# Kernel tuning notes

Hardware: AMD Instinct MI355X
Metric: run time of the kernel (lower is better)

## Reference

```python
"""Hybrid parallel-branch decoder trunk (2 layers).

Each layer:  x += W_out( sum_n sigmoid(G_n h) * (y_n P_n) ),  h = RMSNorm(x)
  with four causal token mixers y_n run in parallel on the same h, all fed by
  ONE combined input projection of h whose columns are partitioned among
  (A) chunked gMLP spatial gating, (B) DSA-style indexer-selected sparse attention,
  (C) chunkwise-parallel mLSTM, (D) gated short convolution, plus the branch gates;
  then x += W_down(relu(W_up RMSNorm(x))^2).
Input  x: (BATCH, SEQ, D_MODEL) float32; per-layer parameters are stacked on a
leading DEPTH axis.  Output: (BATCH, SEQ, D_MODEL).
"""
import jax, jax.numpy as jnp
from jax import lax
import numpy as np

D_MODEL = 1024
BATCH = 4
SEQ = 4096
DEPTH = 2

N_BRANCH = 4
BRANCH_W = 256
SGU_GROUPS = 4
SGU_GD = BRANCH_W // SGU_GROUPS
SGU_CHUNK = 128
ATT_HEADS = 4
ATT_HD = 64
IDX_HEADS = 8
IDX_HD = 64
TOPK_MAX = 256
QBLOCK = 128
ROPE_THETA = 10000.0
MLSTM_HEADS = 4
MLSTM_HD = 64
MLSTM_CHUNK = 128
CONV_WIDTH = 3
D_FF = 4 * D_MODEL
EPS = 1e-6

SPLIT_SIZES = (
    BRANCH_W, BRANCH_W,
    ATT_HEADS * ATT_HD, ATT_HEADS * ATT_HD, ATT_HEADS * ATT_HD,
    IDX_HEADS * IDX_HD, IDX_HD, IDX_HEADS,
    MLSTM_HEADS * MLSTM_HD, MLSTM_HEADS * MLSTM_HD, MLSTM_HEADS * MLSTM_HD, MLSTM_HEADS * MLSTM_HD,
    MLSTM_HEADS, MLSTM_HEADS,
    BRANCH_W, BRANCH_W, BRANCH_W,
    N_BRANCH * D_MODEL,
)
IN_W = sum(SPLIT_SIZES)


def rms_norm(x, g):
    xf = x.astype(jnp.float32)
    y = xf * lax.rsqrt(jnp.mean(xf * xf, axis=-1, keepdims=True) + EPS)
    return (y * g.astype(jnp.float32)).astype(x.dtype)


def layer_norm_nobias(x, g):
    xf = x.astype(jnp.float32)
    mu = jnp.mean(xf, axis=-1, keepdims=True)
    var = jnp.mean(jnp.square(xf - mu), axis=-1, keepdims=True)
    return ((xf - mu) * lax.rsqrt(var + EPS) * g.astype(jnp.float32)).astype(x.dtype)


def rotary(x, pos):
    d = x.shape[-1]
    half = d // 2
    inv = jnp.float32(ROPE_THETA) ** (-jnp.arange(half, dtype=jnp.float32) * 2.0 / d)
    ang = pos.astype(jnp.float32)[:, None] * inv[None, :]
    cos = jnp.cos(ang)[None, :, None, :]
    sin = jnp.sin(ang)[None, :, None, :]
    xf = x.astype(jnp.float32)
    x1, x2 = xf[..., :half], xf[..., half:]
    return jnp.concatenate([x1 * cos - x2 * sin, x2 * cos + x1 * sin], axis=-1).astype(x.dtype)


def sgu_mix(u, v, norm_g, w_s, b_s):
    bn, s, w = v.shape
    v = rms_norm(v, norm_g).reshape(bn, s // SGU_CHUNK, SGU_CHUNK, SGU_GROUPS, SGU_GD)
    mask = jnp.tril(jnp.ones((SGU_CHUNK, SGU_CHUNK), dtype=w_s.dtype))
    mixed = jnp.einsum('gts,bcsgd->bctgd', w_s * mask, v) + b_s.T[:, :, None]
    return u * mixed.reshape(bn, s, w)


def dsa_attention(q, k, v, q_idx, k_idx, w_idx):
    bn, s = q.shape[:2]
    n_sel = min(TOPK_MAX, s // 4)
    nb = s // QBLOCK
    kpos = jnp.arange(s)

    def to_blocks(a):
        return jnp.moveaxis(a.reshape((bn, nb, QBLOCK) + a.shape[2:]), 1, 0)

    def one_block(args):
        blk, qb, qib, wb = args
        tpos = blk * QBLOCK + jnp.arange(QBLOCK)
        rel = jax.nn.relu(jnp.einsum('bqhd,bsd->bqhs', qib, k_idx).astype(jnp.float32) * (IDX_HD ** -0.5))
        score = jnp.einsum('bqh,bqhs->bqs', wb.astype(jnp.float32) * (IDX_HEADS ** -0.5), rel)
        causal = kpos[None, :] <= tpos[:, None]
        score = jnp.where(causal[None], score, -jnp.inf)
        _, idx = lax.top_k(score, n_sel)
        valid = idx <= tpos[None, :, None]
        ks = jax.vmap(lambda a, i: a[i])(k, idx)
        vs = jax.vmap(lambda a, i: a[i])(v, idx)
        logits = jnp.einsum('bqhd,bqkhd->bhqk', qb, ks).astype(jnp.float32) * (ATT_HD ** -0.5)
        logits = jnp.where(valid[:, None], logits, -jnp.inf)
        p = jax.nn.softmax(logits, axis=-1).astype(vs.dtype)
        return jnp.einsum('bhqk,bqkhd->bqhd', p, vs)

    out = lax.map(one_block, (jnp.arange(nb), to_blocks(q), to_blocks(q_idx), to_blocks(w_idx)))
    return jnp.moveaxis(out, 0, 1).reshape(bn, s, -1)


def mlstm_chunkwise(q, k, v, i_pre, f_pre):
    bn, s, nh, d = q.shape
    nc = s // MLSTM_CHUNK
    L = MLSTM_CHUNK

    def chunks(a):
        a = a.astype(jnp.float32).reshape((bn, nc, L) + a.shape[2:])
        return jnp.moveaxis(a, (1, 3), (0, 2))

    xs = (chunks(q), chunks(k * (d ** -0.5)), chunks(v), chunks(i_pre), chunks(f_pre))
    tril = jnp.tril(jnp.ones((L, L), dtype=bool))

    def step(carry, inp):
        c_st, n_st, m_st = carry
        qc, kc, vc, ig, fg = inp
        b = jnp.cumsum(jax.nn.log_sigmoid(fg), axis=-1)
        dmat = jnp.where(tril, b[..., :, None] - b[..., None, :] + ig[..., None, :], -jnp.inf)
        inter = b + m_st[..., None]
        mj = jnp.maximum(inter, jnp.max(dmat, axis=-1))
        a = jnp.exp(dmat - mj[..., None]) * jnp.einsum('bhjd,bhsd->bhjs', qc, kc)
        w_inter = jnp.exp(inter - mj)
        num = w_inter[..., None] * jnp.einsum('bhjd,bhde->bhje', qc, c_st) + jnp.einsum('bhjs,bhse->bhje', a, vc)
        den = w_inter * jnp.einsum('bhjd,bhd->bhj', qc, n_st) + jnp.sum(a, axis=-1)
        h = num / jnp.maximum(jnp.abs(den), jnp.exp(-mj))[..., None]
        b_last = b[..., -1]
        m_new = mj[..., -1]
        wk = jnp.exp(b_last[..., None] - b + ig - m_new[..., None])
        decay = jnp.exp(b_last + m_st - m_new)
        c_new = decay[..., None, None] * c_st + jnp.einsum('bhs,bhsd,bhse->bhde', wk, kc, vc)
        n_new = decay[..., None] * n_st + jnp.einsum('bhs,bhsd->bhd', wk, kc)
        return (c_new, n_new, m_new), h

    init = (jnp.zeros((bn, nh, d, d), jnp.float32), jnp.zeros((bn, nh, d), jnp.float32),
            jnp.zeros((bn, nh), jnp.float32))
    _, hs = lax.scan(step, init, xs)
    return jnp.moveaxis(hs, (0, 2), (1, 3)).reshape(bn, s, nh, d)


def short_conv(b_gate, c_gate, x_in, w):
    z = c_gate * x_in
    y = lax.conv_general_dilated(z, w[:, None, :], window_strides=(1,), padding=[(CONV_WIDTH - 1, 0)],
                                 dimension_numbers=('NWC', 'WIO', 'NWC'), feature_group_count=z.shape[-1])
    return b_gate * y


def hybrid_mixer(h, pos, w_in, sgu_norm, sgu_w, sgu_b, q_norm, k_norm, kidx_norm,
                 i_bias, f_bias, mlstm_norm, conv_w, w_branch, w_out):
    bn, s, _ = h.shape
    proj = h @ w_in
    offsets = np.cumsum(SPLIT_SIZES)[:-1].tolist()
    (a_u, a_v, b_q, b_k, b_v, b_qi, b_ki, b_wi, c_q, c_k, c_v, c_o, c_i, c_f,
     d_b, d_c, d_x, g) = jnp.split(proj, offsets, axis=-1)

    def heads(a, nh):
        return a.reshape(bn, s, nh, -1)

    y_a = sgu_mix(jax.nn.gelu(a_u), jax.nn.gelu(a_v), sgu_norm, sgu_w, sgu_b)
    q = rotary(rms_norm(heads(b_q, ATT_HEADS), q_norm), pos)
    k = rotary(rms_norm(heads(b_k, ATT_HEADS), k_norm), pos)
    v = heads(b_v, ATT_HEADS)
    qi = rotary(heads(b_qi, IDX_HEADS), pos)
    ki = rotary(layer_norm_nobias(b_ki, kidx_norm)[:, :, None, :], pos)[:, :, 0, :]
    y_b = dsa_attention(q, k, v, qi, ki, b_wi)
    hc = mlstm_chunkwise(heads(c_q, MLSTM_HEADS), heads(c_k, MLSTM_HEADS), heads(c_v, MLSTM_HEADS),
                         c_i + i_bias, c_f + f_bias).astype(h.dtype)
    hc = rms_norm(hc, mlstm_norm.reshape(MLSTM_HEADS, MLSTM_HD)).reshape(bn, s, -1)
    y_c = jax.nn.sigmoid(c_o) * hc
    y_d = short_conv(d_b, d_c, d_x, conv_w)
    gates = jax.nn.sigmoid(g.reshape(bn, s, N_BRANCH, D_MODEL))
    merged = gates[:, :, 0] * (y_a @ w_branch[0])
    merged = merged + gates[:, :, 1] * (y_b @ w_branch[1])
    merged = merged + gates[:, :, 2] * (y_c @ w_branch[2])
    merged = merged + gates[:, :, 3] * (y_d @ w_branch[3])
    return merged @ w_out


def squared_relu_mlp(h, w_up, w_down):
    return jnp.square(jax.nn.relu(h @ w_up)) @ w_down


def setup_inputs(seed: int = 0) -> dict:
    key = jax.random.key(seed)
    ks = jax.random.split(key, 20)
    f32 = jnp.float32

    def nrm(k, shape, scale):
        return jax.random.normal(k, shape, f32) * scale

    def gain(k, shape):
        return 1.0 + 0.02 * jax.random.normal(k, shape, f32)

    f_bias = jnp.linspace(3.0, 6.0, MLSTM_HEADS, dtype=f32)[None, :] + 0.1 * jax.random.normal(ks[11], (DEPTH, MLSTM_HEADS), f32)
    return {
        "x": nrm(ks[0], (BATCH, SEQ, D_MODEL), 1.0),
        "ln_mix": gain(ks[1], (DEPTH, D_MODEL)),
        "w_in": nrm(ks[2], (DEPTH, D_MODEL, IN_W), D_MODEL ** -0.5),
        "sgu_norm": gain(ks[3], (DEPTH, BRANCH_W)),
        "sgu_w": nrm(ks[4], (DEPTH, SGU_GROUPS, SGU_CHUNK, SGU_CHUNK), SGU_CHUNK ** -0.5),
        "sgu_b": gain(ks[5], (DEPTH, SGU_GROUPS, SGU_CHUNK)),
        "q_norm": gain(ks[6], (DEPTH, ATT_HD)),
        "k_norm": gain(ks[7], (DEPTH, ATT_HD)),
        "kidx_norm": gain(ks[8], (DEPTH, IDX_HD)),
        "mlstm_i_bias": nrm(ks[10], (DEPTH, MLSTM_HEADS), 0.1),
        "mlstm_f_bias": f_bias,
        "mlstm_norm": gain(ks[12], (DEPTH, MLSTM_HEADS * MLSTM_HD)),
        "conv_w": nrm(ks[13], (DEPTH, CONV_WIDTH, BRANCH_W), CONV_WIDTH ** -0.5),
        "w_branch": nrm(ks[14], (DEPTH, N_BRANCH, BRANCH_W, D_MODEL), BRANCH_W ** -0.5),
        "w_out": nrm(ks[15], (DEPTH, D_MODEL, D_MODEL), D_MODEL ** -0.5),
        "ln_mlp": gain(ks[16], (DEPTH, D_MODEL)),
        "w_up": nrm(ks[17], (DEPTH, D_MODEL, D_FF), D_MODEL ** -0.5),
        "w_down": nrm(ks[18], (DEPTH, D_FF, D_MODEL), D_FF ** -0.5),
    }


def reference(x, ln_mix, w_in, sgu_norm, sgu_w, sgu_b, q_norm, k_norm, kidx_norm,
              mlstm_i_bias, mlstm_f_bias, mlstm_norm, conv_w, w_branch, w_out,
              ln_mlp, w_up, w_down):
    pos = jnp.arange(x.shape[1], dtype=jnp.int32)
    for l in range(DEPTH):
        h = rms_norm(x, ln_mix[l])
        x = x + hybrid_mixer(h, pos, w_in[l], sgu_norm[l], sgu_w[l], sgu_b[l], q_norm[l], k_norm[l],
                             kidx_norm[l], mlstm_i_bias[l], mlstm_f_bias[l], mlstm_norm[l],
                             conv_w[l], w_branch[l], w_out[l])
        h = rms_norm(x, ln_mlp[l])
        x = x + squared_relu_mlp(h, w_up[l], w_down[l])
    return x
```

## Files before the change

kernel.hip:

```cpp
#define MK_MULTI 0
#include <hip/hip_runtime.h>
#include <hip/hip_cooperative_groups.h>
#include <cstdio>
#include <cstdint>
namespace cg = cooperative_groups;

#define LAS __attribute__((address_space(3)))
typedef unsigned short bf16_t;
typedef short bf16x8 __attribute__((ext_vector_type(8)));
typedef float f32x4 __attribute__((ext_vector_type(4)));
typedef float f32x2 __attribute__((ext_vector_type(2)));
typedef unsigned u32x4 __attribute__((ext_vector_type(4)));
typedef unsigned u32x2 __attribute__((ext_vector_type(2)));

constexpr int D = 1024, NB = 4, S = 4096, M = NB * S, DEPTH = 2, FF = 4096, INW = 7760;
constexpr int O_AU = 0, O_AV = 256, O_BQ = 512, O_BK = 768, O_BV = 1024, O_QI = 1280, O_KI = 1792, O_WI = 1856,
              O_CQ = 1864, O_CK = 2120, O_CV = 2376, O_CO = 2632, O_CI = 2888, O_CF = 2892, O_DB = 2896, O_DC = 3152, O_DX = 3408, O_G = 3664;
constexpr int PW = 3840;
constexpr int P_AU = 0, P_AV = 256, P_Q = 512, P_K = 768, P_V = 1024, P_QI = 1280, P_CQ = 1792, P_CK = 2048, P_CV = 2304, P_CO = 2560,
              P_DB = 2816, P_DC = 3072, P_DX = 3328, P_KI = 3584;
constexpr float EPS = 1e-6f;
constexpr int NWAVES = 8, NT = 512;

constexpr size_t MiB = 1u << 20;
// ... 204 lines not shown
                    for (int n = 0; n < 2; ++n) { x1[n] = acc[ai][0][m][n] * rs; x2[n] = acc[ai][1][m][n] * rs; }
                    if (mode == 2) {
                        float s = 0.f;
#pragma unroll
                        for (int n = 0; n < 2; ++n) s += (x1[n][0] + x1[n][1]) + (x1[n][2] + x1[n][3]) + (x2[n][0] + x2[n][1]) + (x2[n][2] + x2[n][3]);
                        s += __shfl_xor(s, 16); s += __shfl_xor(s, 32); const float mu = s * (1.f / 64.f);
#pragma unroll
                        for (int n = 0; n < 2; ++n) { x1[n] = x1[n] - mu; x2[n] = x2[n] - mu; }
                    }
                    if (mode) {
                        float q = 0.f;
#pragma unroll
                        for (int n = 0; n < 2; ++n) { const f32x4 a = x1[n] * x1[n], b = x2[n] * x2[n]; q += (a[0] + a[1]) + (a[2] + a[3]) + (b[0] + b[1]) + (b[2] + b[3]); }
                        q += __shfl_xor(q, 16); q += __shfl_xor(q, 32); const float rr = rsqrtf(q * (1.f / 64.f) + EPS);
#pragma unroll
                        for (int n = 0; n < 2; ++n) { x1[n] = x1[n] * rr * g1[n]; x2[n] = x2[n] * rr * g2[n]; }
                    }
                    f32x4 o1[2], o2[2];
#pragma unroll
                    for (int n = 0; n < 2; ++n) { const f32x4 c = *(const f32x4*)(cs + (size_t)pos * 32 + 8 * fq + 4 * n), s = *(const f32x4*)(sn + (size_t)pos * 32 + 8 * fq + 4 * n);
                        o1[n] = x1[n] * c - x2[n] * s; o2[n] = x2[n] * c + x1[n] * s; }
                    bf16_t* op = P + (size_t)row * PW + 256 * T + 64 * wc + 8 * fq;
                    *(u32x4*)op = pack8(o1[0], o1[1]); *(u32x4*)(op + 32) = pack8(o2[0], o2[1]);
                    if (T == 14) { bf16_t* kp = KI + (size_t)row * 64 + 8 * fq; *(u32x4*)kp = pack8(o1[0], o1[1]); *(u32x4*)(kp + 32) = pack8(o2[0], o2[1]); }
                }
            return;
        }
        const int act = (T <= 1) ? 1 : 0; const float sc = (T == 8) ? 0.125f : 1.0f;
#pragma unroll
        for (int ai = 0; ai < 2; ++ai)
#pragma unroll
            for (int m = 0; m < 4; ++m) {
                const int row = row0 + ai * 128 + m * 16; const float rs = row_scale(ssq, row) * sc;
                bf16_t* op = P + (size_t)row * PW + 256 * T + 32 * wc + 8 * fq; float qv = 0.f;
#pragma unroll
                for (int bj = 0; bj < 2; ++bj) { f32x4 v0 = acc[ai][bj][m][0] * rs, v1 = acc[ai][bj][m][1] * rs;
                    if (act) {
#pragma unroll
                        for (int e = 0; e < 4; ++e) { v0[e] = gelu_tanh_f(v0[e]); v1[e] = gelu_tanh_f(v1[e]); }
                        const f32x4 a2 = v0 * v0, b2 = v1 * v1; qv += ((a2[0] + a2[1]) + (a2[2] + a2[3])) + ((b2[0] + b2[1]) + (b2[2] + b2[3])); }
                    *(u32x4*)(op + bj * 128) = pack8(v0, v1);
                    if (T == 4 || T == 9) { bf16_t* vp = (T == 4 ? VT : CVT) + ((size_t)((row >> 12) * 256 + bj * 128 + 32 * wc + 8 * fq)) * S + (row & (S - 1));
#pragma unroll
                        for (int e = 0; e < 4; ++e) { vp[(size_t)e * S] = (bf16_t)f2bf(v0[e]); vp[(size_t)(4 + e) * S] = (bf16_t)f2bf(v1[e]); } } }
                if (T == 1) { qv += __shfl_xor(qv, 16); qv += __shfl_xor(qv, 32); if (fq == 0) ssqv[(size_t)row * 4 + wc] = qv; }
            }
    }
};

struct EpiPlain {
    static constexpr bool PERM = true;
    bf16_t* O; int ldc; int zcols;
    __device__ __forceinline__ void operator()(const Acc& acc, const Unit& u, int wr, int wc, int fr, int fq) const {
        const int row0 = u.pm * 256 + wr * 64 + fr; const int col0 = u.z * zcols + u.pn * 256 + 32 * wc + 8 * fq;
#pragma unroll
        for (int ai = 0; ai < 2; ++ai)
#pragma unroll
            for (int m = 0; m < 4; ++m) { bf16_t* op = O + (size_t)(row0 + ai * 128 + m * 16) * ldc + col0;
#pragma unroll
                for (int bj = 0; bj < 2; ++bj) *(u32x4*)(op + bj * 128) = pack8(acc[ai][bj][m][0], acc[ai][bj][m][1]); }
    }
};

struct EpiGate {
    static constexpr bool PERM = true;
    bf16_t* MG; const bf16_t* BR; const float* ssq;
    __device__ __forceinline__ void operator()(const Acc& acc, const Unit& u, int wr, int wc, int fr, int fq) const {
        const int row0 = u.pm * 256 + wr * 64 + fr; const int ch0 = u.pn * 64 + 16 * wc + 4 * fq;
#pragma unroll
        for (int ai = 0; ai < 2; ++ai)
#pragma unroll
            for (int m = 0; m < 4; ++m) {
                const int row = row0 + ai * 128 + m * 16; const float rs = row_scale(ssq, row);
                const bf16_t* bp = BR + (size_t)row * 4096 + ch0; f32x4 o = (f32x4){0.f, 0.f, 0.f, 0.f};
#pragma unroll
                for (int bj = 0; bj < 2; ++bj)
#pragma unroll
                    for (int n = 0; n < 2; ++n) { const u32x2 w = *(const u32x2*)(bp + (2 * bj + n) * 1024); const f32x4 a = acc[ai][bj][m][n] * rs;
                        o[0] += sigmoid_f(a[0]) * lo_bf(w.x); o[1] += sigmoid_f(a[1]) * hi_bf(w.x); o[2] += sigmoid_f(a[2]) * lo_bf(w.y); o[3] += sigmoid_f(a[3]) * hi_bf(w.y); }
                u32x2 ow; ow.x = cvt_pk_bf16(o[0], o[1]); ow.y = cvt_pk_bf16(o[2], o[3]);
                *(u32x2*)(MG + (size_t)row * 1024 + ch0) = ow;
            }
    }
};

struct EpiResid {
    static constexpr bool PERM = true;
    const float* resf; bf16_t* X; float* outf; float* ssq;
    __device__ __forceinline__ void operator()(const Acc& acc, const Unit& u, int wr, int wc, int fr, int fq) const {
        const int row0 = u.pm * 256 + wr * 64 + fr; const int col0 = u.pn * 256 + 32 * wc + 8 * fq;
#pragma unroll
        for (int ai = 0; ai < 2; ++ai)
#pragma unroll
            for (int m = 0; m < 4; ++m) {
                const int row = row0 + ai * 128 + m * 16; const size_t off = (size_t)row * 1024 + col0; float q = 0.f;
#pragma unroll
                for (int bj = 0; bj < 2; ++bj) {
                    f32x4 r0, r1;
                    if (resf) { r0 = *(const f32x4*)(resf + off + bj * 128); r1 = *(const f32x4*)(resf + off + bj * 128 + 4); }
                    else { const u32x4 w = *(const u32x4*)(X + off + bj * 128); r0 = (f32x4){lo_bf(w.x), hi_bf(w.x), lo_bf(w.y), hi_bf(w.y)}; r1 = (f32x4){lo_bf(w.z), hi_bf(w.z), lo_bf(w.w), hi_bf(w.w)}; }
                    const f32x4 x0 = r0 + acc[ai][bj][m][0], x1 = r1 + acc[ai][bj][m][1];
                    if (outf) { *(f32x4*)(outf + off + bj * 128) = x0; *(f32x4*)(outf + off + bj * 128 + 4) = x1; }
                    else {
                        const f32x4 a = x0 * x0, b = x1 * x1; q += ((a[0] + a[1]) + (a[2] + a[3])) + ((b[0] + b[1]) + (b[2] + b[3]));
                        *(u32x4*)(X + off + bj * 128) = pack8(x0, x1); }
                }
                if (!outf) { q += __shfl_xor(q, 16); q += __shfl_xor(q, 32); if (fq == 0) ssq[(size_t)row * 16 + 4 * u.pn + wc] = q; }
            }
    }
};

struct EpiUp {
    static constexpr bool PERM = true;
    bf16_t* H; const float* ssq;
    __device__ __forceinline__ void operator()(const Acc& acc, const Unit& u, int wr, int wc, int fr, int fq) const {
        const int row0 = u.pm * 256 + wr * 64 + fr; const int col0 = u.pn * 256 + 32 * wc + 8 * fq;
#pragma unroll
        for (int ai = 0; ai < 2; ++ai)
#pragma unroll
            for (int m = 0; m < 4; ++m) { const int row = row0 + ai * 128 + m * 16; const float rs = row_scale(ssq, row); bf16_t* op = H + (size_t)row * FF + col0;
#pragma unroll
                for (int bj = 0; bj < 2; ++bj) { f32x4 v0 = acc[ai][bj][m][0] * rs, v1 = acc[ai][bj][m][1] * rs;
#pragma unroll
                    for (int e = 0; e < 4; ++e) { v0[e] = fmaxf(v0[e], 0.f); v1[e] = fmaxf(v1[e], 0.f); }
                    *(u32x4*)(op + bj * 128) = pack8(v0 * v0, v1 * v1); } }
    }
};
}
struct Args {
    const float* in[18]; float* out; unsigned char* ws; int ph_lo, ph_hi; int coop, pad;
};
struct Frame { LAS unsigned char* lds; int tid, lane, wave, G, vcu; };
constexpr int PTR_OFF = LDS_BYTES - 512;
enum { I_X = 0, I_LN_MIX, I_W_IN, I_SGU_NORM, I_SGU_W, I_SGU_B, I_Q_NORM, I_K_NORM, I_KIDX_NORM, I_I_BIAS, I_F_BIAS, I_MNORM, I_CONV_W, I_W_BRANCH, I_W_OUT, I_LN_MLP, I_W_UP, I_W_DOWN, I_OUT, I_WS };
__device__ __forceinline__ unsigned char* ptr_at(const Frame& F, int i) { const LAS unsigned* p = (const LAS unsigned*)(F.lds + PTR_OFF) + 2 * i;
    const unsigned lo = __builtin_amdgcn_readfirstlane(p[0]), hi = __builtin_amdgcn_readfirstlane(p[1]);
    typedef __attribute__((address_space(1))) unsigned char* gptr_t;
    return (unsigned char*)(gptr_t)(((unsigned long long)hi << 32) | lo); }
#define INP(i) ((const float*)ptr_at(F, (i)))
#define WSP(off) (ptr_at(F, I_WS) + (off))
constexpr size_t WS_GT = 512 * 1024;
constexpr size_t WS_RSA = 256 * 1024, WS_RSB = 320 * 1024;
__device__ __forceinline__ size_t maskt_idx(int m, int w) { const int b = m >> 12, t = m & (S - 1); return ((size_t)(b * 64 + (w >> 1)) * S + t) * 2 + (w & 1); }
// ... 105 lines not shown
    for (int it = gw; it < NIT; it += NGW) {
        int r = it;
        if (r < I_WIN) { conv_item<1>(win, D, INW, ((bf16_t*)WSP(WS_WIN)), scr, r, PW, F.lane, gmix); continue; } r -= I_WIN;
        if (r < I_WG) { conv_item<2>(win, D, INW, ((bf16_t*)WSP(WS_WG)), scr, r, 4096, F.lane, gmix); continue; } r -= I_WG;
        if (r < 4 * I_BR) { const int nb = r / I_BR; conv_item<0>(INP(I_W_BRANCH) + ((size_t)l * 4 + nb) * 256 * D, 256, D, ((bf16_t*)WSP(WS_WBR)) + (size_t)nb * 1024 * 256, scr, r % I_BR, 1024, F.lane); continue; } r -= 4 * I_BR;
        conv_item<0>(INP(I_W_OUT) + (size_t)l * D * D, D, D, ((bf16_t*)WSP(WS_WOUT)), scr, r, D, F.lane);
    }
}
__device__ __forceinline__ void convert_mlp_weights(Frame& F, int l) {

    LAS float* scr = (LAS float*)(F.lds + F.wave * 16384);
    const int gw = F.vcu * NWAVES + F.wave, NGW = F.G * NWAVES;
    constexpr int I_UP = (D / 64) * (FF / 32), I_DN = (FF / 64) * (D / 32);
    for (int it = gw; it < I_UP + I_DN; it += NGW) {
        if (it < I_UP) conv_item<0>(INP(I_W_UP) + (size_t)l * D * FF, D, FF, ((bf16_t*)WSP(WS_WUP)), scr, it, FF, F.lane, INP(I_LN_MLP) + l * D);
        else conv_item<0>(INP(I_W_DOWN) + (size_t)l * FF * D, FF, D, ((bf16_t*)WSP(WS_WDN)), scr, it - I_UP, D, F.lane);
    }
}
__device__ __forceinline__ void prologue_rows(Frame& F) {
    float* COS = (float*)WSP(WS_COS); float* SIN = (float*)WSP(WS_SIN); float* SSQA = (float*)WSP(WS_SSQA); bf16_t* XG = (bf16_t*)WSP(WS_XG); const float* x = INP(I_X); const float* ln_mix = INP(I_LN_MIX);
    const int gt = F.vcu * NT + F.tid, NGT = F.G * NT;
    for (int i = gt; i < S * 32; i += NGT) { const int pos = i >> 5, k = i & 31; const float inv = powf(10000.f, -(float)k * 2.0f / 64.f); const float ang = (float)pos * inv; COS[i] = cosf(ang); SIN[i] = sinf(ang); }
    const int gw = F.vcu * NWAVES + F.wave, NGW = F.G * NWAVES;
    for (int m = gw; m < M; m += NGW) {
        const f32x4* xr = (const f32x4*)(x + (size_t)m * D) + F.lane;
        unsigned long long* o8 = (unsigned long long*)(XG + (size_t)m * D) + F.lane; float tot = 0.f;
#pragma unroll
        for (int j = 0; j < 4; ++j) { const f32x4 v = xr[64 * j]; float s = (v[0] * v[0] + v[1] * v[1]) + (v[2] * v[2] + v[3] * v[3]);
            s += __shfl_xor(s, 1); s += __shfl_xor(s, 2); s += __shfl_xor(s, 4); s += __shfl_xor(s, 8);
            tot += s;
            o8[64 * j] = (unsigned long long)pk2(v[0], v[1]) | ((unsigned long long)pk2(v[2], v[3]) << 32); }
        tot += __shfl_xor(tot, 16); tot += __shfl_xor(tot, 32);
        if (F.lane == 0) ((float*)WSP(WS_RSA))[m] = rsqrtf(tot * (1.f / 1024.f) + EPS);
    }
}
__device__ __forceinline__ void finalize_rs(Frame& F, size_t ssq_off, size_t rs_off) {
    const float* ssq = (const float*)WSP(ssq_off); float* rs = (float*)WSP(rs_off);
    for (int row = F.vcu * NT + F.tid; row < M; row += F.G * NT) { const f32x4* sp = (const f32x4*)(ssq + (size_t)row * 16); const f32x4 a = sp[0], b = sp[1], c = sp[2], d = sp[3];
        const float t = ((a[0] + a[1]) + (a[2] + a[3])) + ((b[0] + b[1]) + (b[2] + b[3])) + ((c[0] + c[1]) + (c[2] + c[3])) + ((d[0] + d[1]) + (d[2] + d[3]));
        rs[row] = rsqrtf(t * (1.0f / 1024.0f) + EPS); }
}

__device__ __forceinline__ void sgu_simple(Frame& F, int l) {
    bf16_t* PROJ = (bf16_t*)WSP(WS_BIG); bf16_t* Y = (bf16_t*)WSP(WS_Y); const float* sgu_norm = INP(I_SGU_NORM); const float* sgu_w = INP(I_SGU_W); const float* sgu_b = INP(I_SGU_B);
    LAS float* r_s = (LAS float*)F.lds; LAS float* vn = r_s + 128;
    const float* gain = sgu_norm + l * 256; const float* sw = sgu_w + (size_t)l * 4 * 128 * 128; const float* sb = sgu_b + l * 4 * 128;
    for (int item = F.vcu; item < 512; item += F.G) {
        const int g = item & 3, m0 = (item >> 2) * 128;
        for (int i = 0; i < 16; ++i) { const int tok = F.wave * 16 + i; const u32x2 w = *(const u32x2*)(PROJ + (size_t)(m0 + tok) * PW + P_AV + 4 * F.lane);
            const float a = lo_bf(w.x), b = hi_bf(w.x), c = lo_bf(w.y), d = hi_bf(w.y); const float ss = wave_sum((a * a + b * b) + (c * c + d * d));
            if (F.lane == 0) r_s[tok] = rsqrtf(ss * (1.f / 256.f) + EPS); }
        __syncthreads();
        for (int idx = F.tid; idx < 8192; idx += NT) { const int s = idx >> 6, d = idx & 63; vn[idx] = bf2f(PROJ[(size_t)(m0 + s) * PW + P_AV + g * 64 + d]) * r_s[s] * gain[g * 64 + d]; }
        __syncthreads();
        const int d = F.tid & 63, tq = F.tid >> 6;
        for (int tl = tq; tl < 128; tl += 8) { const float* w = sw + ((size_t)g * 128 + tl) * 128; float acc = 0.f;
// ... 266 lines not shown
    }
}

constexpr size_t WS_KI = 234 * MiB;
template <int J, unsigned MSK>
__device__ __forceinline__ void tr_stage(unsigned (&a)[32]) {
#pragma unroll
    for (int k = 0; k < 32; ++k) if ((k & J) == 0) { const unsigned t = (a[k] ^ (a[k + J] >> J)) & MSK; a[k] ^= t; a[k + J] ^= (t << J); }
}
__device__ __forceinline__ void transpose32(unsigned (&a)[32]) {
    tr_stage<16, 0x0000FFFFu>(a); tr_stage<8, 0x00FF00FFu>(a); tr_stage<4, 0x0F0F0F0Fu>(a); tr_stage<2, 0x33333333u>(a); tr_stage<1, 0x55555555u>(a);
}
__device__ __forceinline__ int wave_total_i(int v) {
    v += __builtin_amdgcn_update_dpp(0, v, 0x111, 0xf, 0xf, false);
    v += __builtin_amdgcn_update_dpp(0, v, 0x112, 0xf, 0xf, false);
    v += __builtin_amdgcn_update_dpp(0, v, 0x114, 0xf, 0xf, false);
    v += __builtin_amdgcn_update_dpp(0, v, 0x118, 0xf, 0xf, false);
    v += __builtin_amdgcn_update_dpp(0, v, 0x142, 0xa, 0xf, false);
    v += __builtin_amdgcn_update_dpp(0, v, 0x143, 0xc, 0xf, false);
    return __builtin_amdgcn_readlane(v, 63);
}
__device__ __forceinline__ void indexer_mfma(Frame& F) {
    const float* MISC = (const float*)WSP(WS_MISC); unsigned long long* MASKT = (unsigned long long*)WSP(WS_MASK); const bf16_t* PROJ = (const bf16_t*)WSP(WS_BIG); const bf16_t* KI = (const bf16_t*)WSP(WS_KI);
    LAS float* sc = (LAS float*)F.lds;
    const int lane = F.lane, r32 = lane & 31, hi = lane >> 5, wv = F.wave;
    for (int pi = F.vcu; pi < 1024; pi += F.G) {
        const int b = pi >> 8, pp = pi & 255;
#pragma unroll 1
        for (int half = 0; half < 2; ++half) {
            const int t0 = 8 * (half == 0 ? pp : 511 - pp), m0 = b * S + t0, tq = t0 + wv;
            unsigned long long myword = 0ull;
            if (t0 + 8 <= 256) {
                const int lo = 64 * lane; myword = (tq >= lo + 63) ? ~0ull : (tq < lo ? 0ull : ((2ull << (tq - lo)) - 1ull));
                MASKT[(size_t)(b * 64 + lane) * S + tq] = myword;
                continue;
            }
            const int nmax = t0 + 8, ntile = (nmax + 31) >> 5;
            bf16x8 qa[2][4]; float wq[2][4][4];
#pragma unroll
            for (int i = 0; i < 2; ++i) {
                const bf16_t* qp = PROJ + (size_t)(m0 + 4 * i + (r32 >> 3)) * PW + P_QI + (r32 & 7) * 64 + 8 * hi;
#pragma unroll
                for (int s = 0; s < 4; ++s) qa[i][s] = *(const bf16x8*)(qp + 16 * s);
#pragma unroll
                for (int qq = 0; qq < 4; ++qq) { const f32x4 w4 = *(const f32x4*)(MISC + (size_t)(m0 + 4 * i + qq) * 16 + 4 * hi);
#pragma unroll
                    for (int e = 0; e < 4; ++e) wq[i][qq][e] = w4[e] * (0.125f * 0.35355339059327373f); }
            }
            bf16x8 kring[4][4];
#define IDX_LOADK(u_, j_) do { const int key_ = 32 * (j_) + r32; const int krow_ = key_ < nmax ? key_ : nmax - 1; const bf16_t* kp_ = KI + (size_t)(b * S + krow_) * 64 + 8 * hi; \
    _Pragma("unroll") for (int s_ = 0; s_ < 4; ++s_) kring[u_][s_] = *(const bf16x8*)(kp_ + 16 * s_); } while (0)
#pragma unroll
            for (int u = 0; u < 4; ++u) IDX_LOADK(u, wv + 8 * u);
            for (int jb = wv; jb < ntile; jb += 32) {
#pragma unroll
                for (int u = 0; u < 4; ++u) {
                    const int j = jb + 8 * u;
                    if (j < ntile) {
                        const int key = 32 * j + r32;
                        bf16x8 kb[4];
#pragma unroll
                        for (int s = 0; s < 4; ++s) kb[s] = kring[u][s];
                        IDX_LOADK(u, j + 32);
#pragma unroll
                        for (int i = 0; i < 2; ++i) {
                            f32x16 d;
#pragma unroll
                            for (int r = 0; r < 16; ++r) d[r] = 0.f;
#pragma unroll
                            for (int s = 0; s < 4; ++s) d = __builtin_amdgcn_mfma_f32_32x32x16_bf16(qa[i][s], kb[s], d, 0, 0, 0);
                            float part[4];
#pragma unroll
                            for (int qq = 0; qq < 4; ++qq) { float a = 0.f;
#pragma unroll
                                for (int e = 0; e < 4; ++e) a = fmaf(wq[i][qq][e], fmaxf(d[4 * qq + e], 0.f), a);
                                part[qq] = a; }
                            auto s01 = __builtin_amdgcn_permlane32_swap(__float_as_uint(part[0]), __float_as_uint(part[1]), false, false);
                            auto s23 = __builtin_amdgcn_permlane32_swap(__float_as_uint(part[2]), __float_as_uint(part[3]), false, false);
                            const float v01 = __uint_as_float(s01[0]) + __uint_as_float(s01[1]), v23 = __uint_as_float(s23[0]) + __uint_as_float(s23[1]);
                            const int qA = 4 * i + hi, qB = 4 * i + 2 + hi;
                            sc[qA * 4096 + key] = (key <= t0 + qA) ? v01 : -INFINITY;
                            sc[qB * 4096 + key] = (key <= t0 + qB) ? v23 : -INFINITY;
                        }
                    }
                }
            }
#undef IDX_LOADK
            __syncthreads();
            const int nvalid = 32 * ntile; const LAS float* srow = sc + wv * 4096 + lane;
            unsigned pa[32], pb[32];
#pragma unroll
            for (int r = 0; r < 32; ++r) { const float v = srow[64 * r]; pa[r] = fkey(v) & (unsigned)((64 * r + lane - nvalid) >> 31); }
            transpose32(pa);
            const bool two = nvalid > 2048;
            if (two) {
#pragma unroll
                for (int r = 0; r < 32; ++r) { const float v = srow[64 * (32 + r)]; pb[r] = fkey(v) & (unsigned)((64 * (32 + r) + lane - nvalid) >> 31); }
                transpose32(pb);
            } else {
#pragma unroll
                for (int r = 0; r < 32; ++r) pb[r] = 0u;
            }
            unsigned aA = ~0u, aB = ~0u, Tk = 0u; int base = 0;
#pragma unroll
            for (int bit = 31; bit >= 0; --bit) {
                const unsigned wa = pa[31 - bit], wb = pb[31 - bit];
                const int tot = wave_total_i(__builtin_popcount(wa & aA) + __builtin_popcount(wb & aB));
                const bool take = (base + tot >= 256);
                const unsigned flip = take ? 0u : ~0u;
                aA &= (wa ^ flip); aB &= (wb ^ flip);
                if (take) Tk |= (1u << bit); else base += tot;
            }
            const int ngt = base, neq = wave_total_i(__builtin_popcount(aA) + __builtin_popcount(aB));
            if (ngt + neq == 256) {
#pragma unroll
                for (int r = 0; r < 64; ++r) { const float v = srow[64 * r]; const unsigned k = fkey(v) & (unsigned)((64 * r + lane - nvalid) >> 31);
                    const unsigned long long wsel = __ballot(k >= Tk); if (lane == r) myword = wsel; }
            } else {
                int need = 256 - ngt;
#pragma unroll 1
                for (int r = 0; r < 64; ++r) { const float v = srow[64 * r]; const unsigned k = fkey(v) & (unsigned)((64 * r + lane - nvalid) >> 31);
                    unsigned long long wsel = __ballot(k > Tk), em = __ballot(k == Tk);
                    if (em != 0ull && need > 0) { int c = __builtin_popcountll(em); while (c > need) { em &= ~(1ull << (63 - __builtin_clzll(em))); --c; } need -= c; wsel |= em; }
                    if (lane == r) myword = wsel; }
            }
            MASKT[(size_t)(b * 64 + lane) * S + tq] = myword;
            __syncthreads();
        }
    }
}

constexpr size_t WS_CVT = 236 * MiB;
__device__ __forceinline__ void mlstm2_mfma(Frame& F, int l) {
    const float* MISC = (const float*)WSP(WS_MISC); const float* STATE = (const float*)WSP(WS_STATE); const bf16_t* PROJ = (const bf16_t*)WSP(WS_BIG); const bf16_t* CVT = (const bf16_t*)WSP(WS_CVT);
    bf16_t* Y = (bf16_t*)WSP(WS_Y); const float* i_bias = INP(I_I_BIAS); const float* f_bias = INP(I_F_BIAS); const float* mnorm = INP(I_MNORM);
    const int lane = F.lane, r32 = lane & 31, hi = lane >> 5, grp = F.wave >> 2, w4 = F.wave & 3, lg = F.tid & 255;
    constexpr int KROWB = 144, VROWB = 272, GB = 49152;
    LAS unsigned char* gb = F.lds + grp * GB;
    LAS float* bc = (LAS float*)gb;
    LAS float* gs = bc + 128;
    LAS float* npv = gs + 128;
    LAS float* wsum = npv + 64;
    LAS unsigned char* ct = gb + 2048;
    LAS unsigned char* kt = ct + 9216;
    LAS unsigned char* vt = kt + 18432;
    for (int it0 = 2 * F.vcu; it0 < 512; it0 += 2 * F.G) {
        const int item = it0 + grp, bh = item >> 5, c = item & 31, b = bh >> 2, h = bh & 3, m0 = b * S + c * 128;
// ... 178 lines not shown
        float* st = STATE + (size_t)item * STATE_STRIDE;
#pragma unroll
        for (int r = 0; r < 16; ++r) st[(32 * et + (r & 3) + 8 * (r >> 2) + 4 * hi) * 64 + 32 * dt + r32] = acc[r];
        nsum += __shfl_xor(nsum, 32);
        if (et == 0 && hi == 0) st[4096 + 32 * dt + r32] = nsum;
        if (lg == 0) st[4160] = Bc;
        __syncthreads();
    }
}
#ifndef MK_MULTI
#define MK_MULTI 0
#endif
constexpr int N_PHASES = 1 + 10 * DEPTH;

__global__ void __launch_bounds__(NT, 2) mk_fwd(Args args) {
    extern __shared__ __attribute__((aligned(16))) unsigned char lds_raw[];
    Frame F;
    F.lds = (LAS unsigned char*)lds_raw; F.tid = threadIdx.x; F.lane = F.tid & 63; F.wave = __builtin_amdgcn_readfirstlane(F.tid >> 6);
    F.G = gridDim.x; { const int bx_ = blockIdx.x; F.vcu = (F.G % 8 == 0) ? (bx_ % 8) * (F.G / 8) + bx_ / 8 : bx_; }
    if (F.tid < 20) { const unsigned long long pv = F.tid < 18 ? (unsigned long long)args.in[F.tid < 18 ? F.tid : 0] : (F.tid == 18 ? (unsigned long long)args.out : (unsigned long long)args.ws);
        *(LAS unsigned long long*)(F.lds + PTR_OFF + 8 * F.tid) = pv; }
    if (F.tid < 2) *(LAS unsigned*)(F.lds + PTR_OFF + 256 + 4 * F.tid) = 0u;
    __syncthreads();
    XcdBarrier xbar; xbar.bar = (unsigned*)(args.ws + WS_BAR); xbar.x = 0; xbar.st = (volatile LAS unsigned*)(F.lds + PTR_OFF + 256);
    if (args.coop) xbar = xcd_barrier_post((unsigned*)(args.ws + WS_BAR), (volatile LAS unsigned*)(F.lds + PTR_OFF + 256));
    const int lo = args.ph_lo, hi = args.ph_hi; const bool coop = args.coop != 0;
#define RUN(k) (lo <= (k) && (k) < hi)
#define LAUNDER() asm volatile("" : "+v"(F.tid), "+v"(F.lane))
#define SEAM(k) do { if (coop && RUN(k) && RUN((k) + 1)) { if ((k) == 0) cg::this_grid().sync(); else xcd_barrier(xbar); } } while (0)
    const int bx = (int)blockIdx.x;

    if (RUN(0)) { LAUNDER(); convert_mix_weights(F, 0); prologue_rows(F);
        if (blockIdx.x == 0 && F.tid < DEPTH * 192) { const int l_ = F.tid / 192, r_ = F.tid % 192, w_ = r_ / 64, i_ = r_ % 64; ((float*)WSP(WS_GT))[F.tid] = INP(I_Q_NORM + w_)[l_ * 64 + i_]; } }
    SEAM(0);
#pragma unroll 1
    for (int l = 0; l < DEPTH; ++l) {
        const int pb = 1 + 10 * l;
        if (RUN(pb + 0)) { LAUNDER();
            pg8::Gemm<D, D, D, 256u * D * 2, 0, 256u * D * 2, 0> g{(const bf16_t*)WSP(WS_XG), (const bf16_t*)WSP(WS_WIN)};
            pg8::StaticOrder So; So.init(M, PW, F.G, bx);
            epi::EpiProj E{(bf16_t*)WSP(WS_BIG), (float*)WSP(WS_MISC), (const float*)WSP(WS_RSA), (const float*)WSP(WS_COS), (const float*)WSP(WS_SIN), (const float*)WSP(WS_GT) + l * 192, (bf16_t*)WSP(WS_VT), (bf16_t*)WSP(WS_KI), (bf16_t*)WSP(WS_CVT), (float*)WSP(WS_SSQV)};
            pg8::gemm_phase<epi::EpiProj, pg8::StaticOrder, true>(F.lds, g, So, E, F.tid);
        }
        SEAM(pb + 0);
        if (RUN(pb + 1)) { LAUNDER(); sgu_mfma(F, l); conv_simple(F, l); indexer_mfma(F); mlstm1_mfma(F, l); }
        SEAM(pb + 1);
        if (RUN(pb + 2)) { LAUNDER(); attn_mfma(F, l); mlstm2_mfma(F, l); }
        SEAM(pb + 2);
        if (RUN(pb + 3)) { LAUNDER();
            pg8::Gemm<256, D, 256, 256u * D * 2, 256u * 2, 256u * 256 * 2, 1024u * 256 * 2> g{(const bf16_t*)WSP(WS_Y), (const bf16_t*)WSP(WS_WBR)};
            pg8::SuperOrder<0> So; So.init(F.G, bx);
            epi::EpiPlain E{(bf16_t*)WSP(WS_BIG), 4096, 1024};
            pg8::gemm_phase<epi::EpiPlain, pg8::SuperOrder<0>, true>(F.lds, g, So, E, F.tid);
        }
        if (coop && RUN(pb + 3) && RUN(pb + 4)) { asm volatile("s_waitcnt vmcnt(0)" ::: "memory"); __syncthreads(); __builtin_amdgcn_fence(__ATOMIC_ACQUIRE, "agent"); asm volatile("s_waitcnt vmcnt(0)" ::: "memory"); __syncthreads(); }
        if (RUN(pb + 4)) { LAUNDER();
            pg8::Gemm<D, D, D, 256u * D * 2, 0, 256u * D * 2, 0> g{(const bf16_t*)WSP(WS_XG), (const bf16_t*)WSP(WS_WG)};
            pg8::SuperOrder<1> So; So.init(F.G, bx);
            epi::EpiGate E{(bf16_t*)WSP(WS_MG), (const bf16_t*)WSP(WS_BIG), (const float*)WSP(WS_RSA)};
            pg8::gemm_phase<epi::EpiGate, pg8::SuperOrder<1>, true>(F.lds, g, So, E, F.tid);
        }
        SEAM(pb + 4);
        if (RUN(pb + 5)) { LAUNDER();
            pg8::Gemm<D, D, D, 256u * D * 2, 0, 256u * D * 2, 0> g{(const bf16_t*)WSP(WS_MG), (const bf16_t*)WSP(WS_WOUT)};
            pg8::StaticOrder So; So.init(M, D, F.G, bx);
            epi::EpiResid E{l == 0 ? INP(I_X) : nullptr, (bf16_t*)WSP(WS_XG), nullptr, (float*)WSP(WS_SSQB)};
            pg8::gemm_phase<epi::EpiResid, pg8::StaticOrder, true>(F.lds, g, So, E, F.tid);
            __syncthreads();
            convert_mlp_weights(F, l);
        }
        SEAM(pb + 5);
        if (RUN(pb + 6)) { LAUNDER(); finalize_rs(F, WS_SSQB, WS_RSB); }
        SEAM(pb + 6);
        if (RUN(pb + 7)) { LAUNDER();
            pg8::Gemm<D, D, D, 256u * D * 2, 0, 256u * D * 2, 0> g{(const bf16_t*)WSP(WS_XG), (const bf16_t*)WSP(WS_WUP)};
            pg8::StaticOrder So; So.init(M, FF, F.G, bx);
            epi::EpiUp E{(bf16_t*)WSP(WS_BIG), (const float*)WSP(WS_RSB)};
            pg8::gemm_phase<epi::EpiUp, pg8::StaticOrder, true>(F.lds, g, So, E, F.tid);
            if (l + 1 < DEPTH) { __syncthreads(); convert_mix_weights(F, l + 1); }
        }
        SEAM(pb + 7);
        if (RUN(pb + 8)) { LAUNDER();
            pg8::Gemm<FF, FF, FF, 256u * FF * 2, 0, 256u * FF * 2, 0> g{(const bf16_t*)WSP(WS_BIG), (const bf16_t*)WSP(WS_WDN)};
            pg8::StaticOrder So; So.init(M, D, F.G, bx);
            epi::EpiResid E{nullptr, (bf16_t*)WSP(WS_XG), (l + 1 < DEPTH) ? nullptr : (float*)ptr_at(F, I_OUT), (float*)WSP(WS_SSQA)};
            pg8::gemm_phase<epi::EpiResid, pg8::StaticOrder, true>(F.lds, g, So, E, F.tid);
        }
        SEAM(pb + 8);
        if (RUN(pb + 9)) { LAUNDER(); if (l + 1 < DEPTH) finalize_rs(F, WS_SSQA, WS_RSA); }
        SEAM(pb + 9);
    }
#undef RUN
#undef SEAM
}

extern "C" void kernel_launch(void* const* d_in, const int* in_sizes, int n_in, void* d_out, int out_size, void* d_ws, size_t ws_size, hipStream_t stream) {
    static int grid = 0;
// ... 23 lines not shown
```

Baseline: 1.945 ms.

## Batch epilogue loads, fp16 indexer scores with 16-bit radix select, tiled KI layout

Several independent changes. The gate, residual and up-projection epilogues now issue all their residual/branch/row-scale loads up front to raise memory-level parallelism. The prologue handles four rows per wave with nontemporal loads. The indexer stores its key projection in a tiled layout for coalesced MFMA operand loads, keeps scores in LDS as fp16, and runs a 16-bit radix top-k instead of a 32-bit one. Barrier setup is also restructured per-XCD, with an optional skew sleep before the GEMM phases (zero by default). The fp16 scores coarsen the top-k selection and can change which keys are picked when scores tie, and the extra epilogue prefetches raise register pressure.

```diff
diff --git a/kernel.hip b/kernel.hip
--- a/kernel.hip
+++ b/kernel.hip
@@ -250,7 +250,8 @@
                         o1[n] = x1[n] * c - x2[n] * s; o2[n] = x2[n] * c + x1[n] * s; }
                     bf16_t* op = P + (size_t)row * PW + 256 * T + 64 * wc + 8 * fq;
                     *(u32x4*)op = pack8(o1[0], o1[1]); *(u32x4*)(op + 32) = pack8(o2[0], o2[1]);
-                    if (T == 14) { bf16_t* kp = KI + (size_t)row * 64 + 8 * fq; *(u32x4*)kp = pack8(o1[0], o1[1]); *(u32x4*)(kp + 32) = pack8(o2[0], o2[1]); }
+                    if (T == 14) {
+                        bf16_t* kp = KI + ((size_t)((row >> 5) * 4 + (fq >> 1)) * 64 + (fq & 1) * 32 + (row & 31)) * 8; *(u32x4*)kp = pack8(o1[0], o1[1]); *(u32x4*)(kp + 2 * 64 * 8) = pack8(o2[0], o2[1]); }
                 }
             return;
         }
@@ -295,20 +296,28 @@
     bf16_t* MG; const bf16_t* BR; const float* ssq;
     __device__ __forceinline__ void operator()(const Acc& acc, const Unit& u, int wr, int wc, int fr, int fq) const {
         const int row0 = u.pm * 256 + wr * 64 + fr; const int ch0 = u.pn * 64 + 16 * wc + 4 * fq;
-#pragma unroll
-        for (int ai = 0; ai < 2; ++ai)
+        float rsv[8];
+#pragma unroll
+        for (int i = 0; i < 8; ++i) rsv[i] = ssq[row0 + (i >> 2) * 128 + (i & 3) * 16];
+#pragma unroll
+        for (int ai = 0; ai < 2; ++ai) {
+            u32x2 bw[4][4];
+#pragma unroll
+            for (int m = 0; m < 4; ++m)
+#pragma unroll
+                for (int nb = 0; nb < 4; ++nb) bw[m][nb] = *(const u32x2*)(BR + (size_t)(row0 + ai * 128 + m * 16) * 4096 + ch0 + nb * 1024);
 #pragma unroll
             for (int m = 0; m < 4; ++m) {
-                const int row = row0 + ai * 128 + m * 16; const float rs = row_scale(ssq, row);
-                const bf16_t* bp = BR + (size_t)row * 4096 + ch0; f32x4 o = (f32x4){0.f, 0.f, 0.f, 0.f};
+                const int row = row0 + ai * 128 + m * 16; const float rs = rsv[ai * 4 + m]; f32x4 o = (f32x4){0.f, 0.f, 0.f, 0.f};
 #pragma unroll
                 for (int bj = 0; bj < 2; ++bj)
 #pragma unroll
-                    for (int n = 0; n < 2; ++n) { const u32x2 w = *(const u32x2*)(bp + (2 * bj + n) * 1024); const f32x4 a = acc[ai][bj][m][n] * rs;
+                    for (int n = 0; n < 2; ++n) { const u32x2 w = bw[m][2 * bj + n]; const f32x4 a = acc[ai][bj][m][n] * rs;
                         o[0] += sigmoid_f(a[0]) * lo_bf(w.x); o[1] += sigmoid_f(a[1]) * hi_bf(w.x); o[2] += sigmoid_f(a[2]) * lo_bf(w.y); o[3] += sigmoid_f(a[3]) * hi_bf(w.y); }
                 u32x2 ow; ow.x = cvt_pk_bf16(o[0], o[1]); ow.y = cvt_pk_bf16(o[2], o[3]);
                 *(u32x2*)(MG + (size_t)row * 1024 + ch0) = ow;
             }
+        }
     }
 };
 
@@ -318,16 +327,30 @@
     __device__ __forceinline__ void operator()(const Acc& acc, const Unit& u, int wr, int wc, int fr, int fq) const {
         const int row0 = u.pm * 256 + wr * 64 + fr; const int col0 = u.pn * 256 + 32 * wc + 8 * fq;
 #pragma unroll
-        for (int ai = 0; ai < 2; ++ai)
+        for (int ai = 0; ai < 2; ++ai) {
+            f32x4 r[4][2][2];
+            if (resf) {
+#pragma unroll
+                for (int m = 0; m < 4; ++m)
+#pragma unroll
+                    for (int bj = 0; bj < 2; ++bj) { const float* rp = resf + (size_t)(row0 + ai * 128 + m * 16) * 1024 + col0 + bj * 128; r[m][bj][0] = *(const f32x4*)rp; r[m][bj][1] = *(const f32x4*)(rp + 4); }
+            } else {
+                u32x4 w[4][2];
+#pragma unroll
+                for (int m = 0; m < 4; ++m)
+#pragma unroll
+                    for (int bj = 0; bj < 2; ++bj) w[m][bj] = *(const u32x4*)(X + (size_t)(row0 + ai * 128 + m * 16) * 1024 + col0 + bj * 128);
+#pragma unroll
+                for (int m = 0; m < 4; ++m)
+#pragma unroll
+                    for (int bj = 0; bj < 2; ++bj) { const u32x4 q = w[m][bj]; r[m][bj][0] = (f32x4){lo_bf(q.x), hi_bf(q.x), lo_bf(q.y), hi_bf(q.y)}; r[m][bj][1] = (f32x4){lo_bf(q.z), hi_bf(q.z), lo_bf(q.w), hi_bf(q.w)}; }
+            }
 #pragma unroll
             for (int m = 0; m < 4; ++m) {
                 const int row = row0 + ai * 128 + m * 16; const size_t off = (size_t)row * 1024 + col0; float q = 0.f;
 #pragma unroll
                 for (int bj = 0; bj < 2; ++bj) {
-                    f32x4 r0, r1;
-                    if (resf) { r0 = *(const f32x4*)(resf + off + bj * 128); r1 = *(const f32x4*)(resf + off + bj * 128 + 4); }
-                    else { const u32x4 w = *(const u32x4*)(X + off + bj * 128); r0 = (f32x4){lo_bf(w.x), hi_bf(w.x), lo_bf(w.y), hi_bf(w.y)}; r1 = (f32x4){lo_bf(w.z), hi_bf(w.z), lo_bf(w.w), hi_bf(w.w)}; }
-                    const f32x4 x0 = r0 + acc[ai][bj][m][0], x1 = r1 + acc[ai][bj][m][1];
+                    const f32x4 x0 = r[m][bj][0] + acc[ai][bj][m][0], x1 = r[m][bj][1] + acc[ai][bj][m][1];
                     if (outf) { *(f32x4*)(outf + off + bj * 128) = x0; *(f32x4*)(outf + off + bj * 128 + 4) = x1; }
                     else {
                         const f32x4 a = x0 * x0, b = x1 * x1; q += ((a[0] + a[1]) + (a[2] + a[3])) + ((b[0] + b[1]) + (b[2] + b[3]));
@@ -335,6 +358,7 @@
                 }
                 if (!outf) { q += __shfl_xor(q, 16); q += __shfl_xor(q, 32); if (fq == 0) ssq[(size_t)row * 16 + 4 * u.pn + wc] = q; }
             }
+        }
     }
 };
 
@@ -343,10 +367,13 @@
     bf16_t* H; const float* ssq;
     __device__ __forceinline__ void operator()(const Acc& acc, const Unit& u, int wr, int wc, int fr, int fq) const {
         const int row0 = u.pm * 256 + wr * 64 + fr; const int col0 = u.pn * 256 + 32 * wc + 8 * fq;
+        float rsv[8];
+#pragma unroll
+        for (int i = 0; i < 8; ++i) rsv[i] = ssq[row0 + (i >> 2) * 128 + (i & 3) * 16];
 #pragma unroll
         for (int ai = 0; ai < 2; ++ai)
 #pragma unroll
-            for (int m = 0; m < 4; ++m) { const int row = row0 + ai * 128 + m * 16; const float rs = row_scale(ssq, row); bf16_t* op = H + (size_t)row * FF + col0;
+            for (int m = 0; m < 4; ++m) { const int row = row0 + ai * 128 + m * 16; const float rs = rsv[ai * 4 + m]; bf16_t* op = H + (size_t)row * FF + col0;
 #pragma unroll
                 for (int bj = 0; bj < 2; ++bj) { f32x4 v0 = acc[ai][bj][m][0] * rs, v1 = acc[ai][bj][m][1] * rs;
 #pragma unroll
@@ -498,16 +525,20 @@
     const int gt = F.vcu * NT + F.tid, NGT = F.G * NT;
     for (int i = gt; i < S * 32; i += NGT) { const int pos = i >> 5, k = i & 31; const float inv = powf(10000.f, -(float)k * 2.0f / 64.f); const float ang = (float)pos * inv; COS[i] = cosf(ang); SIN[i] = sinf(ang); }
     const int gw = F.vcu * NWAVES + F.wave, NGW = F.G * NWAVES;
-    for (int m = gw; m < M; m += NGW) {
-        const f32x4* xr = (const f32x4*)(x + (size_t)m * D) + F.lane;
-        unsigned long long* o8 = (unsigned long long*)(XG + (size_t)m * D) + F.lane; float tot = 0.f;
-#pragma unroll
-        for (int j = 0; j < 4; ++j) { const f32x4 v = xr[64 * j]; float s = (v[0] * v[0] + v[1] * v[1]) + (v[2] * v[2] + v[3] * v[3]);
-            s += __shfl_xor(s, 1); s += __shfl_xor(s, 2); s += __shfl_xor(s, 4); s += __shfl_xor(s, 8);
-            tot += s;
-            o8[64 * j] = (unsigned long long)pk2(v[0], v[1]) | ((unsigned long long)pk2(v[2], v[3]) << 32); }
-        tot += __shfl_xor(tot, 16); tot += __shfl_xor(tot, 32);
-        if (F.lane == 0) ((float*)WSP(WS_RSA))[m] = rsqrtf(tot * (1.f / 1024.f) + EPS);
+    float* rsa = (float*)WSP(WS_RSA);
+    for (int m0 = gw * 4; m0 < M; m0 += NGW * 4) {
+        f32x4 v[4][4];
+#pragma unroll
+        for (int r = 0; r < 4; ++r)
+#pragma unroll
+            for (int j = 0; j < 4; ++j) v[r][j] = __builtin_nontemporal_load((const f32x4*)(x + (size_t)(m0 + r) * D) + F.lane + 64 * j);
+#pragma unroll
+        for (int r = 0; r < 4; ++r) { float s = 0.f; unsigned long long* o8 = (unsigned long long*)(XG + (size_t)(m0 + r) * D) + F.lane;
+#pragma unroll
+            for (int j = 0; j < 4; ++j) { const f32x4 w = v[r][j]; s += (w[0] * w[0] + w[1] * w[1]) + (w[2] * w[2] + w[3] * w[3]);
+                o8[64 * j] = (unsigned long long)pk2(w[0], w[1]) | ((unsigned long long)pk2(w[2], w[3]) << 32); }
+            s = wave_sum(s);
+            if (F.lane == 0) rsa[m0 + r] = rsqrtf(s * (1.f / 1024.f) + EPS); }
     }
 }
 __device__ __forceinline__ void finalize_rs(Frame& F, size_t ssq_off, size_t rs_off) {
@@ -820,7 +851,7 @@
 }
 __device__ __forceinline__ void indexer_mfma(Frame& F) {
     const float* MISC = (const float*)WSP(WS_MISC); unsigned long long* MASKT = (unsigned long long*)WSP(WS_MASK); const bf16_t* PROJ = (const bf16_t*)WSP(WS_BIG); const bf16_t* KI = (const bf16_t*)WSP(WS_KI);
-    LAS float* sc = (LAS float*)F.lds;
+    LAS unsigned short* sc16 = (LAS unsigned short*)F.lds;
     const int lane = F.lane, r32 = lane & 31, hi = lane >> 5, wv = F.wave;
     for (int pi = F.vcu; pi < 1024; pi += F.G) {
         const int b = pi >> 8, pp = pi & 255;
@@ -846,8 +877,8 @@
                     for (int e = 0; e < 4; ++e) wq[i][qq][e] = w4[e] * (0.125f * 0.35355339059327373f); }
             }
             bf16x8 kring[4][4];
-#define IDX_LOADK(u_, j_) do { const int key_ = 32 * (j_) + r32; const int krow_ = key_ < nmax ? key_ : nmax - 1; const bf16_t* kp_ = KI + (size_t)(b * S + krow_) * 64 + 8 * hi; \
-    _Pragma("unroll") for (int s_ = 0; s_ < 4; ++s_) kring[u_][s_] = *(const bf16x8*)(kp_ + 16 * s_); } while (0)
+#define IDX_LOADK(u_, j_) do { const int jt_ = (j_) < ntile ? (j_) : ntile - 1; const bf16_t* kp_ = KI + ((size_t)((b * S >> 5) + jt_) * 4 * 64 + lane) * 8; \
+    _Pragma("unroll") for (int s_ = 0; s_ < 4; ++s_) kring[u_][s_] = *(const bf16x8*)(kp_ + s_ * 64 * 8); } while (0)
 #pragma unroll
             for (int u = 0; u < 4; ++u) IDX_LOADK(u, wv + 8 * u);
             for (int jb = wv; jb < ntile; jb += 32) {
@@ -877,32 +908,26 @@
                             auto s23 = __builtin_amdgcn_permlane32_swap(__float_as_uint(part[2]), __float_as_uint(part[3]), false, false);
                             const float v01 = __uint_as_float(s01[0]) + __uint_as_float(s01[1]), v23 = __uint_as_float(s23[0]) + __uint_as_float(s23[1]);
                             const int qA = 4 * i + hi, qB = 4 * i + 2 + hi;
-                            sc[qA * 4096 + key] = (key <= t0 + qA) ? v01 : -INFINITY;
-                            sc[qB * 4096 + key] = (key <= t0 + qB) ? v23 : -INFINITY;
+                            const int kpos = ((key & 2047) << 1) + (key >> 11);
+                            sc16[qA * 4096 + kpos] = __builtin_bit_cast(unsigned short, (_Float16)((key <= t0 + qA) ? v01 : -INFINITY));
+                            sc16[qB * 4096 + kpos] = __builtin_bit_cast(unsigned short, (_Float16)((key <= t0 + qB) ? v23 : -INFINITY));
                         }
                     }
                 }
             }
 #undef IDX_LOADK
             __syncthreads();
-            const int nvalid = 32 * ntile; const LAS float* srow = sc + wv * 4096 + lane;
-            unsigned pa[32], pb[32];
-#pragma unroll
-            for (int r = 0; r < 32; ++r) { const float v = srow[64 * r]; pa[r] = fkey(v) & (unsigned)((64 * r + lane - nvalid) >> 31); }
-            transpose32(pa);
-            const bool two = nvalid > 2048;
-            if (two) {
-#pragma unroll
-                for (int r = 0; r < 32; ++r) { const float v = srow[64 * (32 + r)]; pb[r] = fkey(v) & (unsigned)((64 * (32 + r) + lane - nvalid) >> 31); }
-                transpose32(pb);
-            } else {
-#pragma unroll
-                for (int r = 0; r < 32; ++r) pb[r] = 0u;
-            }
+            const int nvalid = 32 * ntile; const LAS unsigned* srow = (const LAS unsigned*)F.lds + wv * 2048 + lane;
+            unsigned kk[32], kc[32];
+#pragma unroll
+            for (int r = 0; r < 32; ++r) { const unsigned w = srow[64 * r]; const unsigned sg = (w & 0x80008000u) >> 15; const unsigned k = w ^ (((sg << 16) - sg) | 0x80008000u);
+                const unsigned vm = ((unsigned)((64 * r + lane - nvalid) >> 31) & 0xFFFFu) | ((unsigned)((2048 + 64 * r + lane - nvalid) >> 31) & 0xFFFF0000u);
+                kc[r] = k & vm; kk[r] = kc[r]; }
+            transpose32(kk);
             unsigned aA = ~0u, aB = ~0u, Tk = 0u; int base = 0;
 #pragma unroll
-            for (int bit = 31; bit >= 0; --bit) {
-                const unsigned wa = pa[31 - bit], wb = pb[31 - bit];
+            for (int bit = 15; bit >= 0; --bit) {
+                const unsigned wa = kk[31 - bit], wb = kk[15 - bit];
                 const int tot = wave_total_i(__builtin_popcount(wa & aA) + __builtin_popcount(wb & aB));
                 const bool take = (base + tot >= 256);
                 const unsigned flip = take ? 0u : ~0u;
@@ -912,15 +937,18 @@
             const int ngt = base, neq = wave_total_i(__builtin_popcount(aA) + __builtin_popcount(aB));
             if (ngt + neq == 256) {
 #pragma unroll
-                for (int r = 0; r < 64; ++r) { const float v = srow[64 * r]; const unsigned k = fkey(v) & (unsigned)((64 * r + lane - nvalid) >> 31);
-                    const unsigned long long wsel = __ballot(k >= Tk); if (lane == r) myword = wsel; }
+                for (int r = 0; r < 32; ++r) { const unsigned long long wlo = __ballot((kc[r] & 0xFFFFu) >= Tk), whi = __ballot((kc[r] >> 16) >= Tk);
+                    if (lane == r) myword = wlo; if (lane == 32 + r) myword = whi; }
             } else {
                 int need = 256 - ngt;
-#pragma unroll 1
-                for (int r = 0; r < 64; ++r) { const float v = srow[64 * r]; const unsigned k = fkey(v) & (unsigned)((64 * r + lane - nvalid) >> 31);
-                    unsigned long long wsel = __ballot(k > Tk), em = __ballot(k == Tk);
-                    if (em != 0ull && need > 0) { int c = __builtin_popcountll(em); while (c > need) { em &= ~(1ull << (63 - __builtin_clzll(em))); --c; } need -= c; wsel |= em; }
-                    if (lane == r) myword = wsel; }
+#pragma unroll
+                for (int hf = 0; hf < 2; ++hf)
+#pragma unroll
+                    for (int r = 0; r < 32; ++r) { const unsigned k = hf ? (kc[r] >> 16) : (kc[r] & 0xFFFFu);
+                        unsigned long long wsel = __ballot(k > Tk), em = __ballot(k == Tk); int c = __builtin_popcountll(em);
+                        if (c > need) { while (c > need) { em &= ~(1ull << (63 - __builtin_clzll(em))); --c; } }
+                        need -= c; wsel |= em;
+                        if (lane == 32 * hf + r) myword = wsel; }
             }
             MASKT[(size_t)(b * 64 + lane) * S + tq] = myword;
             __syncthreads();
@@ -1145,13 +1173,22 @@
         *(LAS unsigned long long*)(F.lds + PTR_OFF + 8 * F.tid) = pv; }
     if (F.tid < 2) *(LAS unsigned*)(F.lds + PTR_OFF + 256 + 4 * F.tid) = 0u;
     __syncthreads();
-    XcdBarrier xbar; xbar.bar = (unsigned*)(args.ws + WS_BAR); xbar.x = 0; xbar.st = (volatile LAS unsigned*)(F.lds + PTR_OFF + 256);
-    if (args.coop) xbar = xcd_barrier_post((unsigned*)(args.ws + WS_BAR), (volatile LAS unsigned*)(F.lds + PTR_OFF + 256));
+#if MK_MULTI
+    int bx = (int)blockIdx.x;
     const int lo = args.ph_lo, hi = args.ph_hi; const bool coop = args.coop != 0;
+#else
+    int bx = (int)blockIdx.x;
+    constexpr int lo = 0, hi = N_PHASES - 1; constexpr bool coop = true;
+    if (F.tid == 0) (void)xb_add(&((unsigned*)(args.ws + WS_BAR))[XB_XCNT(xb_xcc_id())], 1u);
+#endif
+#define XBAR_NOW() XcdBarrier{(unsigned*)WSP(WS_BAR), xb_xcc_id(), (volatile LAS unsigned*)(F.lds + PTR_OFF + 256)}
 #define RUN(k) (lo <= (k) && (k) < hi)
-#define LAUNDER() asm volatile("" : "+v"(F.tid), "+v"(F.lane))
-#define SEAM(k) do { if (coop && RUN(k) && RUN((k) + 1)) { if ((k) == 0) cg::this_grid().sync(); else xcd_barrier(xbar); } } while (0)
-    const int bx = (int)blockIdx.x;
+#define LAUNDER() asm volatile("" : "+v"(F.tid), "+v"(F.lane), "+s"(F.G), "+s"(F.vcu), "+s"(F.wave), "+s"(bx), "+s"(F.lds))
+#ifndef MK_SKEW_SLEEP
+#define MK_SKEW_SLEEP 0
+#endif
+#define SKEW() do { if (coop) { for (unsigned s_ = ((unsigned)blockIdx.x >> 3) & 3u; s_ > 0; --s_) __builtin_amdgcn_s_sleep(MK_SKEW_SLEEP); } } while (0)
+#define SEAM(k) do { if (coop && RUN(k) && RUN((k) + 1)) { if ((k) == 0) cg::this_grid().sync(); else { const XcdBarrier xb_ = XBAR_NOW(); xcd_barrier(xb_); } } } while (0)
 
     if (RUN(0)) { LAUNDER(); convert_mix_weights(F, 0); prologue_rows(F);
         if (blockIdx.x == 0 && F.tid < DEPTH * 192) { const int l_ = F.tid / 192, r_ = F.tid % 192, w_ = r_ / 64, i_ = r_ % 64; ((float*)WSP(WS_GT))[F.tid] = INP(I_Q_NORM + w_)[l_ * 64 + i_]; } }
@@ -1159,7 +1196,7 @@
 #pragma unroll 1
     for (int l = 0; l < DEPTH; ++l) {
         const int pb = 1 + 10 * l;
-        if (RUN(pb + 0)) { LAUNDER();
+        if (RUN(pb + 0)) { LAUNDER(); SKEW();
             pg8::Gemm<D, D, D, 256u * D * 2, 0, 256u * D * 2, 0> g{(const bf16_t*)WSP(WS_XG), (const bf16_t*)WSP(WS_WIN)};
             pg8::StaticOrder So; So.init(M, PW, F.G, bx);
             epi::EpiProj E{(bf16_t*)WSP(WS_BIG), (float*)WSP(WS_MISC), (const float*)WSP(WS_RSA), (const float*)WSP(WS_COS), (const float*)WSP(WS_SIN), (const float*)WSP(WS_GT) + l * 192, (bf16_t*)WSP(WS_VT), (bf16_t*)WSP(WS_KI), (bf16_t*)WSP(WS_CVT), (float*)WSP(WS_SSQV)};
@@ -1170,7 +1207,7 @@
         SEAM(pb + 1);
         if (RUN(pb + 2)) { LAUNDER(); attn_mfma(F, l); mlstm2_mfma(F, l); }
         SEAM(pb + 2);
-        if (RUN(pb + 3)) { LAUNDER();
+        if (RUN(pb + 3)) { LAUNDER(); SKEW();
             pg8::Gemm<256, D, 256, 256u * D * 2, 256u * 2, 256u * 256 * 2, 1024u * 256 * 2> g{(const bf16_t*)WSP(WS_Y), (const bf16_t*)WSP(WS_WBR)};
             pg8::SuperOrder<0> So; So.init(F.G, bx);
             epi::EpiPlain E{(bf16_t*)WSP(WS_BIG), 4096, 1024};
@@ -1195,7 +1232,7 @@
         SEAM(pb + 5);
         if (RUN(pb + 6)) { LAUNDER(); finalize_rs(F, WS_SSQB, WS_RSB); }
         SEAM(pb + 6);
-        if (RUN(pb + 7)) { LAUNDER();
+        if (RUN(pb + 7)) { LAUNDER(); SKEW();
             pg8::Gemm<D, D, D, 256u * D * 2, 0, 256u * D * 2, 0> g{(const bf16_t*)WSP(WS_XG), (const bf16_t*)WSP(WS_WUP)};
             pg8::StaticOrder So; So.init(M, FF, F.G, bx);
             epi::EpiUp E{(bf16_t*)WSP(WS_BIG), (const float*)WSP(WS_RSB)};
```

Result: faster. 1.825 ms (-6.1%).
